# Performance work log

Hardware: AMD Instinct MI355X
Metric: run time of the kernel (lower is better)

Reference implementation:

```python
import jax, jax.numpy as jnp
from jax import lax

D_MODEL = 2048
BATCH = 1
SEQ = 16384
DEPTH = 4
DEC_BATCH = 4
DEC_SEQ = 8192

HEAD_DIM = 128
A_Q_HEADS = 4
A_KV_HEADS = 2
A_HALF_WINDOW = 128
B_GROUPS = ((128, 1), (512, 4), (2048, 16))
B_HEADS_PER_GROUP = 2
B_HEADS = B_HEADS_PER_GROUP * len(B_GROUPS)
C_Q_HEADS = 6
C_KV_HEADS = 2
C_BLOCK = 128
GRID_W = 64
ROPE_THETA = 10000.0
D_FF = 5632
N_BRANCH = 3
NORM_EPS = 1e-6
MASK_VALUE = -1e30

A_Q = A_Q_HEADS * HEAD_DIM
A_KV = A_KV_HEADS * HEAD_DIM
B_W = B_HEADS * HEAD_DIM
C_Q = C_Q_HEADS * HEAD_DIM
C_KV = C_KV_HEADS * HEAD_DIM
A_WIDTH = A_Q + 2 * A_KV
B_WIDTH = 3 * B_W
C_WIDTH = C_Q + 2 * C_KV
IN_WIDTH = A_WIDTH + B_WIDTH + C_WIDTH


def rms_norm(x, g):
    xf = x.astype(jnp.float32)
    y = xf * lax.rsqrt(jnp.mean(xf * xf, axis=-1, keepdims=True) + NORM_EPS)
    return (y * g.astype(jnp.float32)).astype(x.dtype)


def rope_angles(pos, dim):
    inv = ROPE_THETA ** (-jnp.arange(0, dim, 2, dtype=jnp.float32) / dim)
    return pos.astype(jnp.float32)[:, None] * inv[None, :]


def apply_rope(x, ang):
    cos = jnp.cos(ang)[None, :, None, :]
    sin = jnp.sin(ang)[None, :, None, :]
    xf = x.astype(jnp.float32)
    x1, x2 = jnp.split(xf, 2, axis=-1)
    out = jnp.concatenate([x1 * cos - x2 * sin, x2 * cos + x1 * sin], axis=-1)
    return out.astype(x.dtype)


def apply_axial_rope(x, ang_row, ang_col):
    half = HEAD_DIM // 2
    return jnp.concatenate([apply_rope(x[..., :half], ang_row), apply_rope(x[..., half:], ang_col)], axis=-1)


def swiglu(x, w_in, w_out):
    gate, up = jnp.split(x @ w_in, 2, axis=-1)
    return (jax.nn.silu(gate) * up) @ w_out


def banded_attention(q, k, v, half_window, sink=None):
    n, L, hkv, g, dh = q.shape
    blk = half_window
    nb = -(-L // blk)
    lp = nb * blk
    padq = lp - L
    qp = jnp.pad(q, ((0, 0), (0, padq), (0, 0), (0, 0), (0, 0)))
    kp = jnp.pad(k, ((0, 0), (blk, padq + blk), (0, 0), (0, 0)))
    vp = jnp.pad(v, ((0, 0), (blk, padq + blk), (0, 0), (0, 0)))
    qb = qp.reshape(n, nb, blk, hkv, g, dh)
    kb = kp.reshape(n, nb + 2, blk, hkv, dh)
    vb = vp.reshape(n, nb + 2, blk, hkv, dh)
    kw = jnp.concatenate([kb[:, :-2], kb[:, 1:-1], kb[:, 2:]], axis=2)
    vw = jnp.concatenate([vb[:, :-2], vb[:, 1:-1], vb[:, 2:]], axis=2)
    s = jnp.einsum('nbqhgd,nbkhd->nbhgqk', qb, kw, preferred_element_type=jnp.float32) * (dh ** -0.5)
    qpos = jnp.arange(nb)[:, None, None] * blk + jnp.arange(blk)[None, :, None]
    kpos = jnp.arange(nb)[:, None, None] * blk - blk + jnp.arange(3 * blk)[None, None, :]
    valid = (jnp.abs(qpos - kpos) <= half_window) & (kpos >= 0) & (kpos < L)
    s = jnp.where(valid[None, :, None, None], s, MASK_VALUE)
    lse = jax.nn.logsumexp(s, axis=-1)
    if sink is not None:
        lse = jnp.logaddexp(lse, sink.astype(jnp.float32)[None, None, :, :, None])
    p = jnp.exp(s - lse[..., None])
    out = jnp.einsum('nbhgqk,nbkhd->nbqhgd', p.astype(v.dtype), vw)
    out = out.reshape(n, lp, hkv, g, dh)[:, :L]
    lse = lse.transpose(0, 1, 4, 2, 3).reshape(n, lp, hkv, g)[:, :L]
    return out, lse


def mixer_a(q, k, v, sink, ang):
    b, s = q.shape[:2]
    q = apply_rope(q, ang)
    k = apply_rope(k, ang)
    q5 = q.reshape(b, s, A_KV_HEADS, A_Q_HEADS // A_KV_HEADS, HEAD_DIM)
    out, _ = banded_attention(q5, k, v, A_HALF_WINDOW, sink)
    return out.reshape(b, s, A_Q)


def mixer_b(q, k, v, ang):
    b, s = q.shape[:2]
    q = apply_rope(q, ang)
    k = apply_rope(k, ang)
    hpg = B_HEADS_PER_GROUP
    outs, lses = [], []
    for gi, (window, dil) in enumerate(B_GROUPS):
        sl = slice(gi * hpg, (gi + 1) * hpg)

        def to_residue(t):
            t = t[:, :, sl].reshape(b, s // dil, dil, hpg, HEAD_DIM).transpose(0, 2, 1, 3, 4)
            return t.reshape(b * dil, s // dil, hpg, HEAD_DIM)

        o, l = banded_attention(to_residue(q)[:, :, :, None], to_residue(k), to_residue(v), window // (2 * dil))
        o = o.reshape(b, dil, s // dil, hpg, HEAD_DIM).transpose(0, 2, 1, 3, 4).reshape(b, s, hpg, HEAD_DIM)
        l = l.reshape(b, dil, s // dil, hpg).transpose(0, 2, 1, 3).reshape(b, s, hpg)
        outs.append(o)
        lses.append(l)
    lse = jnp.stack(lses, axis=2)
    wts = jax.nn.softmax(lse, axis=2)
    o = jnp.stack(outs, axis=2) * wts[..., None].astype(q.dtype)
    return o.reshape(b, s, B_W)


def mixer_c(q, k, v, gq, gk, ang_row, ang_col):
    b, s = q.shape[:2]
    q = apply_axial_rope(rms_norm(q, gq), ang_row, ang_col)
    k = apply_axial_rope(rms_norm(k, gk), ang_row, ang_col)
    nb = s // C_BLOCK
    grp = C_Q_HEADS // C_KV_HEADS
    qblocks = q.reshape(b, nb, C_BLOCK, C_KV_HEADS, grp, HEAD_DIM).transpose(1, 0, 2, 3, 4, 5)
    scale = HEAD_DIM ** -0.5

    def attend(qblk):
        sc = jnp.einsum('bqhgd,bkhd->bhgqk', qblk, k, preferred_element_type=jnp.float32) * scale
        p = jax.nn.softmax(sc, axis=-1)
        return jnp.einsum('bhgqk,bkhd->bqhgd', p.astype(v.dtype), v)

    out = lax.map(attend, qblocks)
    return out.transpose(1, 0, 2, 3, 4, 5).reshape(b, s, C_Q)


def encoder_layer(x, g_ffn1, w_ffn1_in, w_ffn1_out, g_mix, w_in, a_sink, c_q_norm, c_k_norm,
                  w_branch, w_gate, b_gate, w_o, g_ffn2, w_ffn2_in, w_ffn2_out, ang, ang_row, ang_col):
    b, s, _ = x.shape
    h = x + 0.5 * swiglu(rms_norm(x, g_ffn1), w_ffn1_in, w_ffn1_out)
    u = rms_norm(h, g_mix)
    proj = u @ w_in
    o = 0
    def take(width, heads):
        return proj[..., o:o + width].reshape(b, s, heads, HEAD_DIM)
    qa = take(A_Q, A_Q_HEADS); o += A_Q
    ka = take(A_KV, A_KV_HEADS); o += A_KV
    va = take(A_KV, A_KV_HEADS); o += A_KV
    qb = take(B_W, B_HEADS); o += B_W
    kb = take(B_W, B_HEADS); o += B_W
    vb = take(B_W, B_HEADS); o += B_W
    qc = take(C_Q, C_Q_HEADS); o += C_Q
    kc = take(C_KV, C_KV_HEADS); o += C_KV
    vc = take(C_KV, C_KV_HEADS)
    ya = mixer_a(qa, ka, va, a_sink, ang)
    yb = mixer_b(qb, kb, vb, ang)
    yc = mixer_c(qc, kc, vc, c_q_norm, c_k_norm, ang_row, ang_col)
    br_a = ya @ w_branch[:A_Q]
    br_b = yb @ w_branch[A_Q:A_Q + B_W]
    br_c = yc @ w_branch[A_Q + B_W:]
    gates = jax.nn.sigmoid(u @ w_gate + b_gate).reshape(b, s, N_BRANCH, D_MODEL)
    merged = gates[:, :, 0] * br_a + gates[:, :, 1] * br_b + gates[:, :, 2] * br_c
    h = h + merged @ w_o
    return h + 0.5 * swiglu(rms_norm(h, g_ffn2), w_ffn2_in, w_ffn2_out)


def run_trunk(x, g_ffn1, w_ffn1_in, w_ffn1_out, g_mix, w_in, a_sink, c_q_norm, c_k_norm,
              w_branch, w_gate, b_gate, w_o, g_ffn2, w_ffn2_in, w_ffn2_out, g_final):
    s = x.shape[1]
    pos = jnp.arange(s)
    ang = rope_angles(pos, HEAD_DIM)
    rows = s // GRID_W
    row_id = jnp.repeat(jnp.arange(rows), GRID_W)
    col_id = jnp.tile(jnp.arange(GRID_W), rows)
    ang_row = rope_angles(row_id, HEAD_DIM // 2)
    ang_col = rope_angles(col_id, HEAD_DIM // 2)
    for l in range(DEPTH):
        x = encoder_layer(x, g_ffn1[l], w_ffn1_in[l], w_ffn1_out[l], g_mix[l], w_in[l], a_sink[l],
                          c_q_norm[l], c_k_norm[l], w_branch[l], w_gate[l], b_gate[l], w_o[l],
                          g_ffn2[l], w_ffn2_in[l], w_ffn2_out[l], ang, ang_row, ang_col)
    return rms_norm(x, g_final)


def setup_inputs(seed: int = 0) -> dict:
    key = jax.random.key(seed)
    ks = jax.random.split(key, 24)
    f32 = jnp.float32

    def nrm(k, shape, fan):
        return jax.random.normal(k, shape, f32) * (fan ** -0.5)

    def gain(k, shape):
        return 1.0 + 0.02 * jax.random.normal(k, shape, f32)

    w_branch = jnp.concatenate([
        nrm(ks[10], (DEPTH, A_Q, D_MODEL), A_Q),
        nrm(ks[11], (DEPTH, B_W, D_MODEL), B_W),
        nrm(ks[12], (DEPTH, C_Q, D_MODEL), C_Q)], axis=1)
    return {
        "x_prompt": jax.random.normal(ks[0], (BATCH, SEQ, D_MODEL), f32),
        "x_sample": jax.random.normal(ks[1], (DEC_BATCH, DEC_SEQ, D_MODEL), f32),
        "g_ffn1": gain(ks[2], (DEPTH, D_MODEL)),
        "w_ffn1_in": nrm(ks[3], (DEPTH, D_MODEL, 2 * D_FF), D_MODEL),
        "w_ffn1_out": nrm(ks[4], (DEPTH, D_FF, D_MODEL), D_FF),
        "g_mix": gain(ks[5], (DEPTH, D_MODEL)),
        "w_in": nrm(ks[6], (DEPTH, D_MODEL, IN_WIDTH), D_MODEL),
        "a_sink": 0.1 * jax.random.normal(ks[7], (DEPTH, A_KV_HEADS, A_Q_HEADS // A_KV_HEADS), f32),
        "c_q_norm": gain(ks[8], (DEPTH, HEAD_DIM)),
        "c_k_norm": gain(ks[9], (DEPTH, HEAD_DIM)),
        "w_branch": w_branch,
        "w_gate": nrm(ks[13], (DEPTH, D_MODEL, N_BRANCH * D_MODEL), D_MODEL),
        "b_gate": 0.1 * jax.random.normal(ks[14], (DEPTH, N_BRANCH * D_MODEL), f32),
        "w_o": nrm(ks[15], (DEPTH, D_MODEL, D_MODEL), D_MODEL),
        "g_ffn2": gain(ks[16], (DEPTH, D_MODEL)),
        "w_ffn2_in": nrm(ks[17], (DEPTH, D_MODEL, 2 * D_FF), D_MODEL),
        "w_ffn2_out": nrm(ks[18], (DEPTH, D_FF, D_MODEL), D_FF),
        "g_final": gain(ks[19], (D_MODEL,)),
    }


def reference(x_prompt, x_sample, g_ffn1, w_ffn1_in, w_ffn1_out, g_mix, w_in, a_sink, c_q_norm, c_k_norm,
              w_branch, w_gate, b_gate, w_o, g_ffn2, w_ffn2_in, w_ffn2_out, g_final):
    y_prompt = run_trunk(x_prompt, g_ffn1, w_ffn1_in, w_ffn1_out, g_mix, w_in, a_sink, c_q_norm, c_k_norm,
                         w_branch, w_gate, b_gate, w_o, g_ffn2, w_ffn2_in, w_ffn2_out, g_final)
    y_sample = run_trunk(x_sample, g_ffn1, w_ffn1_in, w_ffn1_out, g_mix, w_in, a_sink, c_q_norm, c_k_norm,
                         w_branch, w_gate, b_gate, w_o, g_ffn2, w_ffn2_in, w_ffn2_out, g_final)
    return (y_prompt, y_sample)
```

## Files before the change

### kernel.hip

```cpp
#include <hip/hip_runtime.h>
#include <cstdio>
#include <cstdint>

#define LAS __attribute__((address_space(3)))
#define GAS __attribute__((address_space(1)))
typedef unsigned short bf16_t;
typedef short bf16x8 __attribute__((ext_vector_type(8)));
typedef short s16x4 __attribute__((ext_vector_type(4)));
typedef float f32x2 __attribute__((ext_vector_type(2)));
typedef float f32x4 __attribute__((ext_vector_type(4)));
typedef float f32x16 __attribute__((ext_vector_type(16)));
typedef unsigned u32x2 __attribute__((ext_vector_type(2)));
typedef unsigned u32x4 __attribute__((ext_vector_type(4)));

constexpr int DM = 2048, DFF = 5632, DEPTH = 4, NSTEP = 2 * DEPTH;
constexpr int S_P = 16384, S_S = 8192;
constexpr int M = 49152;
constexpr int INW = 4608, GATEW = 6144, PGW = INW + GATEW, NFF2 = 2 * DFF;
constexpr int COL_QA = 0, COL_KA = 512, COL_VA = 768, COL_QB = 1024, COL_KB = 1792, COL_VB = 2560, COL_QC = 3328, COL_KC = 4096, COL_VC = 4352;
constexpr int YCOL_A = 0, YCOL_B = 512, YCOL_C = 1280;
constexpr float NORM_EPS = 1e-6f;

__device__ __forceinline__ unsigned cvt_pk_bf16(float lo, float hi) { unsigned r; asm volatile("v_cvt_pk_bf16_f32 %0, %1, %2" : "=v"(r) : "v"(lo), "v"(hi)); return r; }
__device__ __forceinline__ float bf_lo(unsigned w) { return __uint_as_float(w << 16); }
__device__ __forceinline__ float bf_hi(unsigned w) { return __uint_as_float(w & 0xffff0000u); }
__device__ __forceinline__ unsigned f2bf(float f) { unsigned u = __float_as_uint(f); return (u + 0x7fffu + ((u >> 16) & 1u)) >> 16; }
__device__ __forceinline__ unsigned pk2(float lo, float hi) { return f2bf(lo) | (f2bf(hi) << 16); }

namespace pg8 {
constexpr int BM = 256, BK = 64, HALF = 128, HTB = HALF * BK * 2, STAGE_BYTES = 8 * HTB, NXCD = 8, WGM = 8;
__host__ __device__ __forceinline__ int lds_byte(int r, int c) { const int st = (r >> 4) * 2 + (c >> 5), rr = r & 15, cc = c & 31, ob = rr * 64 + cc * 2; return st * 1024 + (ob ^ (((ob >> 9) & 1) << 5)); }
__host__ __device__ __forceinline__ void stage_rc(int b, int& R, int& C) { const int st = b / 1024, sb = b % 1024, swz = sb ^ (((sb >> 9) & 1) << 5); R = (st >> 1) * 16 + swz / 64; C = (st & 1) * 32 + (swz % 64) / 2; }
__host__ __device__ __forceinline__ int perm32(int rho) { const int n = rho >> 4, i = rho & 15; return 8 * (i >> 2) + 4 * n + (i & 3); }

struct Unit { int pm, pn, k0, nt, seg; };
struct StaticOrder {
    int nM, nN, nwg, G, c;
    __device__ void init(int M_, int N_, int G_, int c_) { nM = M_ / BM; nN = N_ / BM; nwg = nM * nN; G = G_; c = c_; }
    __device__ bool next(int i, int& pm, int& pn) const {
        const long L = (long)i * G + c; if (L >= nwg) return false;
        int wgid = (int)L; { const int q = nwg / NXCD, r = nwg % NXCD, xcd = wgid % NXCD, off = wgid / NXCD; wgid = (xcd < r ? xcd * (q + 1) : r * (q + 1) + (xcd - r) * q) + off; }
        const int nig = WGM * nN, gid = wgid / nig, fm = gid * WGM, gsz = (nM - fm) < WGM ? (nM - fm) : WGM;
        pm = fm + ((wgid % nig) % gsz); pn = (wgid % nig) / gsz; return true;
    }
};
struct PlainSched { StaticOrder so; int nt;
    __device__ __forceinline__ bool next(int i, Unit& u) const { u.k0 = 0; u.nt = nt; u.seg = 0; return so.next(i, u.pm, u.pn); } };
struct ChainSched { StaticOrder so;
    __device__ __forceinline__ bool next(int i, Unit& u) const { const int t = i / 3, sg = i - 3 * t; u.seg = sg; u.k0 = sg == 0 ? 0 : (sg == 1 ? 512 : 1280); u.nt = sg == 0 ? 8 : 12; return so.next(t, u.pm, u.pn); } };

typedef f32x4 Acc[2][2][4][2];

struct EpiSwiglu { static constexpr bool PERM = true, CHAIN = false; bf16_t* O;
    __device__ __forceinline__ void operator()(Acc& acc, const Unit& u, int wr, int wc, int fr, int fq) const {
        const int row0 = u.pm * BM + wr * 64 + fr, col0 = u.pn * HALF + wc * 32 + 8 * fq;
#pragma unroll
        for (int ai = 0; ai < 2; ++ai)
#pragma unroll
            for (int m = 0; m < 4; ++m) { bf16_t* rowp = O + (size_t)(row0 + ai * HALF + m * 16) * DFF + col0; float v[8];
#pragma unroll
                for (int n = 0; n < 2; ++n)
#pragma unroll
                    for (int j = 0; j < 4; ++j) { const float g = acc[ai][0][m][n][j], up = acc[ai][1][m][n][j];
                        const float e = __builtin_amdgcn_exp2f(g * -1.4426950408889634f); v[4 * n + j] = g * up * __builtin_amdgcn_rcpf(1.0f + e); }
                u32x4 w; w.x = cvt_pk_bf16(v[0], v[1]); w.y = cvt_pk_bf16(v[2], v[3]); w.z = cvt_pk_bf16(v[4], v[5]); w.w = cvt_pk_bf16(v[6], v[7]);
                *(u32x4*)rowp = w; }
    }
};
struct EpiResid { static constexpr bool PERM = false, CHAIN = false; const float* r0; const float* r1; int split; float* out; float alpha;
    __device__ __forceinline__ void operator()(Acc& acc, const Unit& u, int wr, int wc, int fr, int fq) const {
        const int rowt = u.pm * BM; const float* rb = rowt < split ? r0 + (size_t)rowt * DM : r1 + (size_t)(rowt - split) * DM;
        const int rloc = wr * 64 + fr, col0 = u.pn * BM + wc * 32 + 4 * fq; float* ob = out + (size_t)rowt * DM;
#pragma unroll
        for (int ai = 0; ai < 2; ++ai)
#pragma unroll
            for (int m = 0; m < 4; ++m) { const size_t off = (size_t)(rloc + ai * HALF + m * 16) * DM + col0;
#pragma unroll
                for (int bj = 0; bj < 2; ++bj)
#pragma unroll
                    for (int n = 0; n < 2; ++n) { const f32x4 r = *(const f32x4*)(rb + off + bj * HALF + n * 16); *(f32x4*)(ob + off + bj * HALF + n * 16) = r + acc[ai][bj][m][n] * alpha; }
                asm volatile("" ::: "memory"); }
    }
};
struct EpiProjGate { static constexpr bool PERM = true, CHAIN = false; bf16_t* proj; bf16_t* gates; const float* bias;
    __device__ __forceinline__ void operator()(Acc& acc, const Unit& u, int wr, int wc, int fr, int fq) const {
        const int row0 = u.pm * BM + wr * 64 + fr; const bool isg = u.pn >= INW / BM;
        const int col0 = (isg ? (u.pn - INW / BM) * BM : u.pn * BM) + wc * 32 + 8 * fq;
        bf16_t* base = isg ? gates : proj; const int ldc = isg ? GATEW : INW;
        f32x4 bv[2][2];
#pragma unroll
        for (int bj = 0; bj < 2; ++bj)
#pragma unroll
            for (int n = 0; n < 2; ++n) bv[bj][n] = isg ? *(const f32x4*)(bias + col0 + bj * HALF + 4 * n) : (f32x4){0.f, 0.f, 0.f, 0.f};
#pragma unroll
        for (int ai = 0; ai < 2; ++ai)
#pragma unroll
            for (int m = 0; m < 4; ++m) { bf16_t* rowp = base + (size_t)(row0 + ai * HALF + m * 16) * ldc + col0;
#pragma unroll
                for (int bj = 0; bj < 2; ++bj) { f32x4 v0 = acc[ai][bj][m][0] + bv[bj][0], v1 = acc[ai][bj][m][1] + bv[bj][1];
                    if (isg) {
#pragma unroll
                        for (int j = 0; j < 4; ++j) { v0[j] = __builtin_amdgcn_rcpf(1.0f + __builtin_amdgcn_exp2f(v0[j] * -1.4426950408889634f)); v1[j] = __builtin_amdgcn_rcpf(1.0f + __builtin_amdgcn_exp2f(v1[j] * -1.4426950408889634f)); } }
                    u32x4 w; w.x = cvt_pk_bf16(v0[0], v0[1]); w.y = cvt_pk_bf16(v0[2], v0[3]); w.z = cvt_pk_bf16(v1[0], v1[1]); w.w = cvt_pk_bf16(v1[2], v1[3]);
                    *(u32x4*)(rowp + bj * HALF) = w; } }
    }
};
struct EpiBranch { static constexpr bool PERM = true, CHAIN = true; const bf16_t* gates; bf16_t* O;
    __device__ __forceinline__ void operator()(Acc& acc, const Unit& u, int wr, int wc, int fr, int fq) const {
        const int row0 = u.pm * BM + wr * 64 + fr, col0 = u.pn * BM + wc * 32 + 8 * fq; const int seg = u.seg;
        const int no = seg == 0 ? 0 : (seg == 1 ? DM : 2 * DM), dofs = seg == 2 ? 2 * DM : no + DM;
#pragma unroll
        for (int ai = 0; ai < 2; ++ai)
#pragma unroll
            for (int m = 0; m < 4; ++m) { const size_t row = (size_t)(row0 + ai * HALF + m * 16);
#pragma unroll
                for (int bj = 0; bj < 2; ++bj) { const bf16_t* gp = gates + row * GATEW + col0 + bj * HALF;
                    const u32x4 gn = *(const u32x4*)(gp + no); float s[8];
                    s[0] = bf_lo(gn.x); s[1] = bf_hi(gn.x); s[2] = bf_lo(gn.y); s[3] = bf_hi(gn.y); s[4] = bf_lo(gn.z); s[5] = bf_hi(gn.z); s[6] = bf_lo(gn.w); s[7] = bf_hi(gn.w);
                    if (seg != 2) { const u32x4 gd = *(const u32x4*)(gp + dofs); float d[8];
                        d[0] = bf_lo(gd.x); d[1] = bf_hi(gd.x); d[2] = bf_lo(gd.y); d[3] = bf_hi(gd.y); d[4] = bf_lo(gd.z); d[5] = bf_hi(gd.z); d[6] = bf_lo(gd.w); d[7] = bf_hi(gd.w);
#pragma unroll
                        for (int j = 0; j < 8; ++j) s[j] = s[j] * __builtin_amdgcn_rcpf(fmaxf(d[j], 1e-30f));
                    }
#pragma unroll
                    for (int j = 0; j < 4; ++j) { acc[ai][bj][m][0][j] *= s[j]; acc[ai][bj][m][1][j] *= s[4 + j]; }
                    if (seg == 2) { const f32x4 v0 = acc[ai][bj][m][0], v1 = acc[ai][bj][m][1];
                        u32x4 w; w.x = cvt_pk_bf16(v0[0], v0[1]); w.y = cvt_pk_bf16(v0[2], v0[3]); w.z = cvt_pk_bf16(v1[0], v1[1]); w.w = cvt_pk_bf16(v1[2], v1[3]);
                        *(u32x4*)(O + row * DM + col0 + bj * HALF) = w; } }
                asm volatile("" ::: "memory"); }
    }
};

template <class Epi, class Sched>
__device__ __forceinline__ void gemm_phase(LAS unsigned char* lds, const bf16_t* Ag, const bf16_t* Btg, const int Kp, const Sched& S, const Epi& E) {
    int tid = threadIdx.x; asm volatile("" : "+v"(tid));
    const int wid = __builtin_amdgcn_readfirstlane(tid >> 6), lane = tid & 63, wr = wid >> 2, wc = wid & 3, fr = lane & 15, fq = lane >> 4;
    unsigned voffA[2], voffB[2];
#pragma unroll
    for (int i = 0; i < 2; ++i) { int R, C; stage_rc(tid * 16 + i * 8192, R, C); const int Rb = Epi::PERM ? ((R & ~31) + perm32(R & 31)) : R;
        voffA[i] = (unsigned)(R * Kp + C) * 2u; voffB[i] = (unsigned)(Rb * Kp + C) * 2u; }
    const size_t kstep = (size_t)(BK * 2);
    const size_t hstep = (size_t)HALF * Kp * 2;
    const size_t tstep = 2 * hstep;
    const unsigned ldsw = (unsigned)wid * 1024u;
    const int aoff = lds_byte(wr * 64 + fr, fq * 8), boff = lds_byte(wc * 32 + fr, fq * 8);
#define PG8_SA(b, h) (((b) * 2 + (h)) * HTB)
#define PG8_SB(b, h) ((4 + (b) * 2 + (h)) * HTB)
#define PG8_STAGE(bufoff, gbase, voff) do { _Pragma("unroll") for (int _i = 0; _i < 2; ++_i) \
        __builtin_amdgcn_global_load_lds((const unsigned*)((const char*)(gbase) + (voff)[_i]), (LAS unsigned*)(lds + (bufoff) + ldsw + _i * 8192), 16, 0, 0); } while (0)
#define PG8_LDA(dst, b, h) do { _Pragma("unroll") for (int m = 0; m < 4; ++m) _Pragma("unroll") for (int k = 0; k < 2; ++k) dst[m][k] = *(const LAS bf16x8*)(lds + PG8_SA(b, h) + aoff + m * 2048 + k * 1024); } while (0)
#define PG8_LDB(dst, b, h) do { _Pragma("unroll") for (int n = 0; n < 2; ++n) _Pragma("unroll") for (int k = 0; k < 2; ++k) dst[n][k] = *(const LAS bf16x8*)(lds + PG8_SB(b, h) + boff + n * 2048 + k * 1024); } while (0)
#define PG8_MMA(ai, bj, At, Bt) do { __builtin_amdgcn_s_setprio(1); _Pragma("unroll") for (int m = 0; m < 4; ++m) _Pragma("unroll") for (int n = 0; n < 2; ++n) _Pragma("unroll") for (int k = 0; k < 2; ++k) \
        acc[ai][bj][m][n] = __builtin_amdgcn_mfma_f32_16x16x32_bf16(Bt[n][k], At[m][k], acc[ai][bj][m][n], 0, 0, 0); __builtin_amdgcn_s_setprio(0); } while (0)
#define PG8_WAIT_V(n) asm volatile("s_waitcnt vmcnt(" #n ")" ::: "memory")
#define PG8_WAIT_L(n) asm volatile("s_waitcnt lgkmcnt(" #n ")" ::: "memory")
#define PG8_BAR __builtin_amdgcn_s_barrier()
#define PG8_SCHED __builtin_amdgcn_sched_barrier(0)
    Unit cur, nxt; int ui = 0;
    if (!S.next(0, cur)) return;
    Acc acc;
#pragma unroll
    for (int a = 0; a < 2; ++a)
#pragma unroll
        for (int b = 0; b < 2; ++b)
#pragma unroll
            for (int m = 0; m < 4; ++m)
#pragma unroll
                for (int n = 0; n < 2; ++n) acc[a][b][m][n] = (f32x4){0.f, 0.f, 0.f, 0.f};
    bf16x8 At[4][2], B0[2][2], B1[2][2];
    const char* cA = (const char*)Ag + (size_t)cur.pm * tstep + (size_t)cur.k0 * 2; const char* cB = (const char*)Btg + (size_t)cur.pn * tstep + (size_t)cur.k0 * 2;
    PG8_STAGE(PG8_SB(0, 0), cB, voffB); PG8_STAGE(PG8_SB(0, 1), cB + hstep, voffB); PG8_STAGE(PG8_SA(0, 0), cA, voffA); PG8_STAGE(PG8_SA(0, 1), cA + hstep, voffA);
    if (wr == 1) PG8_BAR;
    PG8_WAIT_V(2); PG8_BAR;
    PG8_STAGE(PG8_SB(1, 0), cB + kstep, voffB); PG8_STAGE(PG8_SA(1, 0), cA + kstep, voffA); PG8_STAGE(PG8_SB(1, 1), cB + hstep + kstep, voffB);
    PG8_WAIT_V(6); PG8_BAR;
    for (;;) {
        const bool has_next = S.next(ui + 1, nxt);
        const char* nA = has_next ? (const char*)Ag + (size_t)nxt.pm * tstep + (size_t)nxt.k0 * 2 : cA; const char* nB = has_next ? (const char*)Btg + (size_t)nxt.pn * tstep + (size_t)nxt.k0 * 2 : cB;
        const int nt = cur.nt;
        for (int t = 0; t < nt; t += 2) {
            const bool last = (t == nt - 2);
            const char* a1 = cA + (size_t)(t + 1) * kstep;
// ... 288 lines not shown
    }
    __syncthreads();
}

__device__ __forceinline__ float wave_sum(float v) {
#pragma unroll
    for (int o = 1; o < 64; o <<= 1) v += __shfl_xor(v, o);
    return v;
}
__device__ __forceinline__ void transpose_item(const float* W, int K, int N, bf16_t* WT, int k0, int n0, int drow, LAS float* scr, int lane) {
#pragma unroll 8
    for (int i = 0; i < 32; ++i) { const int kk = 2 * i + (lane >> 5); scr[kk * 33 + (lane & 31)] = W[(size_t)(k0 + kk) * N + n0 + (lane & 31)]; }
    LDS_WAIT(); asm volatile("" ::: "memory");
    const int c = lane & 7;
#pragma unroll
    for (int j = 0; j < 4; ++j) { const int n = (lane >> 3) + 8 * j; const LAS float* s = scr + (8 * c) * 33 + n;
        u32x4 o; o.x = pk2(s[0 * 33], s[1 * 33]); o.y = pk2(s[2 * 33], s[3 * 33]); o.z = pk2(s[4 * 33], s[5 * 33]); o.w = pk2(s[6 * 33], s[7 * 33]);
        *(GAS u32x4*)(WT + (size_t)(drow + n) * K + k0 + 8 * c) = o; }
    LDS_WAIT(); asm volatile("" ::: "memory");
}
__device__ __forceinline__ void sincos_d(double a, float& s, float& c) {
    const double q = rint(a * 0.63661977236758134308);
    double y = fma(-q, 1.5707963267948966192, a); y = fma(-q, 6.123233995736766e-17, y);
    const double y2 = y * y;
    double sp = 1.0 / 6227020800.0; sp = fma(sp, y2, -1.0 / 39916800.0); sp = fma(sp, y2, 1.0 / 362880.0); sp = fma(sp, y2, -1.0 / 5040.0); sp = fma(sp, y2, 1.0 / 120.0); sp = fma(sp, y2, -1.0 / 6.0); sp = fma(sp, y2, 1.0);
    const double sy = y * sp;
    double cp = -1.0 / 87178291200.0; cp = fma(cp, y2, 1.0 / 479001600.0); cp = fma(cp, y2, -1.0 / 3628800.0); cp = fma(cp, y2, 1.0 / 40320.0); cp = fma(cp, y2, -1.0 / 720.0); cp = fma(cp, y2, 1.0 / 24.0); cp = fma(cp, y2, -0.5); cp = fma(cp, y2, 1.0);
    const int k = (int)q & 3;
    const double ss = (k & 1) ? cp : sy, cc = (k & 1) ? sy : cp;
    s = (float)((k & 2) ? -ss : ss); c = (float)(((k + 1) & 2) ? -cc : cc);
}

struct Args { const float* in[18]; float* out; unsigned char* ws; int ph_lo, ph_hi; };
constexpr int PH_PER_STEP = 10, PH_FINAL = NSTEP * PH_PER_STEP, PH_END = PH_FINAL + 1;

__global__ void __launch_bounds__(NWAVES * 64, 2) fwd_kernel(Args args) {
    extern __shared__ __attribute__((aligned(16))) unsigned char lds[];
    LAS unsigned char* ldsl = (LAS unsigned char*)lds;
    volatile LAS unsigned* MISC = (volatile LAS unsigned*)(ldsl + MISC_OFF);
    const int G = gridDim.x; const int bx = blockIdx.x;
    const int vcu = (G % 8 == 0) ? (bx % 8) * (G / 8) + bx / 8 : bx;
    unsigned char* ws = args.ws;
    gu32* ctl = (gu32*)(ws + WS_CTL);
    for (int u = threadIdx.x; u < (LDS_BYTES - LDSCTL_OFF) / 4; u += NWAVES * 64) ((LAS unsigned*)(ldsl + LDSCTL_OFF))[u] = 0u;
    __syncthreads();
    const int lo = args.ph_lo, hi = args.ph_hi;
    const bool one_launch = (hi - lo) > 1;
    XcdBarrier bar; bar.bar = (unsigned*)(ctl + CW_BAR); bar.x = 0; bar.st = nullptr;
    if (one_launch) bar = xcd_barrier_post((unsigned*)(ctl + CW_BAR), MISC + 8);
    bool first = true;
#ifndef PH_MASK
#define PH_MASK 0xFFFF
#endif
#define PHASE_BEGIN(p) if (((PH_MASK >> ((p) == PH_FINAL ? 10 : (p) % PH_PER_STEP)) & 1) && lo <= (p) && (p) < hi) { if (!first) xcd_barrier(bar); first = false;
#define PHASE_END }

    const float* xp = args.in[0]; const float* xs = args.in[1];
    float* out = args.out;
    f32x2* rope = (f32x2*)(ws + WS_ROPE); f32x2* ropex = (f32x2*)(ws + WS_ROPEX);
    float* lseb = (float*)(ws + WS_LSE);
    bf16_t* U = (bf16_t*)(ws + WS_U); bf16_t* Y = (bf16_t*)(ws + WS_Y);
    bf16_t* ACT = (bf16_t*)(ws + WS_BIG); bf16_t* PROJ = (bf16_t*)(ws + WS_PROJ); bf16_t* GATES = (bf16_t*)(ws + WS_GATES);
    bf16_t* Wb = (bf16_t*)(ws + WS_W);
    const int NGW = G * NWAVES;
#define LOCAL_IDS int tid = threadIdx.x; asm volatile("" : "+v"(tid)); const int lane = tid & 63, wave = __builtin_amdgcn_readfirstlane(tid >> 6), gw = vcu * NWAVES + wave; (void)lane; (void)gw;

    if (lo == 0) {
        int tid = threadIdx.x; asm volatile("" : "+v"(tid));
        const int gt = vcu * NWAVES * 64 + tid, NGT = G * NWAVES * 64;
        for (int e = gt; e < S_P * 64 + 256 * 32; e += NGT) {
            const bool ax = e >= S_P * 64; const int ee = ax ? e - S_P * 64 : e; const int pos = ax ? ee >> 5 : ee >> 6, i = ax ? ee & 31 : ee & 63;
            const double base = ax ? 0.7498942093324559 : 0.8659643233600653; double inv = 1.0; double bp = base; int ii = i;
            for (int b = 0; b < 6; ++b) { if (ii & 1) inv *= bp; bp *= bp; ii >>= 1; }
            float sn, cs; sincos_d((double)pos * inv, sn, cs);
            (ax ? ropex : rope)[ee] = (f32x2){cs, sn};
        }
    }
    for (int s = 0; s < NSTEP; ++s) {
        const int l = s >> 1, which = s & 1, pb = s * PH_PER_STEP;
        PHASE_BEGIN(pb + 0)
            LOCAL_IDS
            if (which == 0) {
                LAS float* scr = (LAS float*)(ldsl + RING_OFF + wave * 16384);
                constexpr int I_FIN = (DM / 64) * (NFF2 / 32), I_FOUT = (DFF / 64) * (DM / 32), I_IN = (DM / 64) * (INW / 32), I_GT = (DM / 64) * (GATEW / 32), I_SQ = (DM / 64) * (DM / 32);
                constexpr int NITEMS = 2 * I_FIN + 2 * I_FOUT + I_IN + I_GT + 2 * I_SQ;
                const float* w_f1in = args.in[3] + (size_t)l * DM * NFF2; const float* w_f1out = args.in[4] + (size_t)l * DFF * DM;
                const float* w_in = args.in[6] + (size_t)l * DM * INW; const float* w_br = args.in[10] + (size_t)l * DM * DM;
                const float* w_gt = args.in[11] + (size_t)l * DM * GATEW; const float* w_o = args.in[13] + (size_t)l * DM * DM;
                const float* w_f2in = args.in[15] + (size_t)l * DM * NFF2; const float* w_f2out = args.in[16] + (size_t)l * DFF * DM;
                for (int it = gw; it < NITEMS; it += NGW) {
                    int r = it;
                    if (r < 2 * I_FIN) { const bool sec = r >= I_FIN; if (sec) r -= I_FIN; const int nblk = NFF2 / 32, kb = r / nblk, nb = r % nblk, n0 = nb * 32;
                        const int half = n0 >= DFF ? 1 : 0, rem = n0 - half * DFF, drow = (rem >> 7) * 256 + half * 128 + (rem & 127);
                        transpose_item(sec ? w_f2in : w_f1in, DM, NFF2, (bf16_t*)((char*)Wb + (sec ? WO_F2IN : WO_F1IN)), kb * 64, n0, drow, scr, lane); continue; }
                    r -= 2 * I_FIN;
                    if (r < 2 * I_FOUT) { const bool sec = r >= I_FOUT; if (sec) r -= I_FOUT; const int nblk = DM / 32, kb = r / nblk, nb = r % nblk;
                        transpose_item(sec ? w_f2out : w_f1out, DFF, DM, (bf16_t*)((char*)Wb + (sec ? WO_F2OUT : WO_F1OUT)), kb * 64, nb * 32, nb * 32, scr, lane); continue; }
                    r -= 2 * I_FOUT;
                    if (r < I_IN) { const int nblk = INW / 32, kb = r / nblk, nb = r % nblk;
                        transpose_item(w_in, DM, INW, (bf16_t*)((char*)Wb + WO_PG), kb * 64, nb * 32, nb * 32, scr, lane); continue; }
                    r -= I_IN;
                    if (r < I_GT) { const int nblk = GATEW / 32, kb = r / nblk, nb = r % nblk;
                        transpose_item(w_gt, DM, GATEW, (bf16_t*)((char*)Wb + WO_PG), kb * 64, nb * 32, INW + nb * 32, scr, lane); continue; }
                    r -= I_GT;
                    { const bool sec = r >= I_SQ; if (sec) r -= I_SQ; const int nblk = DM / 32, kb = r / nblk, nb = r % nblk;
                        transpose_item(sec ? w_o : w_br, DM, DM, (bf16_t*)((char*)Wb + (sec ? WO_WO : WO_BR)), kb * 64, nb * 32, nb * 32, scr, lane); }
                }
            }
            {
                const float* g = (which == 0 ? args.in[2] : args.in[14]) + (size_t)l * DM;
                f32x4 gv[8];
#pragma unroll
                for (int j = 0; j < 8; ++j) gv[j] = ((const f32x4*)g)[lane + 64 * j];
                for (int m = gw; m < M; m += NGW) {
                    const float* xrow = (s == 0) ? (m < S_P ? xp + (size_t)m * DM : xs + (size_t)(m - S_P) * DM) : out + (size_t)m * DM;
                    const GAS f32x4* xr = (const GAS f32x4*)xrow + lane; f32x4 v[8]; float ss = 0.f;
#pragma unroll
                    for (int j = 0; j < 8; ++j) { v[j] = xr[64 * j]; ss += (v[j].x * v[j].x + v[j].y * v[j].y) + (v[j].z * v[j].z + v[j].w * v[j].w); }
                    const float rstd = 1.0f / sqrtf(wave_sum(ss) * (1.0f / DM) + NORM_EPS);
                    GAS u32x2* o8 = (GAS u32x2*)(U + (size_t)m * DM) + lane;
#pragma unroll
                    for (int j = 0; j < 8; ++j) { const f32x4 y = v[j] * rstd * gv[j]; o8[64 * j] = (u32x2){cvt_pk_bf16(y.x, y.y), cvt_pk_bf16(y.z, y.w)}; }
                }
            }
        PHASE_END
        PHASE_BEGIN(pb + 1)
            pg8::PlainSched S; S.so.init(M, NFF2, G, bx); S.nt = DM / 64;
            pg8::EpiSwiglu E{ACT};
            pg8::gemm_phase<pg8::EpiSwiglu, pg8::PlainSched>(ldsl + RING_OFF, U, (const bf16_t*)((char*)Wb + (which ? WO_F2IN : WO_F1IN)), DM, S, E);
        PHASE_END
        PHASE_BEGIN(pb + 2)
            pg8::PlainSched S; S.so.init(M, DM, G, bx); S.nt = DFF / 64;
            pg8::EpiResid E{s == 0 ? xp : out, s == 0 ? xs : out + (size_t)S_P * DM, S_P, out, 0.5f};
            pg8::gemm_phase<pg8::EpiResid, pg8::PlainSched>(ldsl + RING_OFF, ACT, (const bf16_t*)((char*)Wb + (which ? WO_F2OUT : WO_F1OUT)), DFF, S, E);
        PHASE_END
        if (which == 0) {
        PHASE_BEGIN(pb + 3)
            LOCAL_IDS
            const float* g = args.in[5] + (size_t)l * DM;
            f32x4 gv[8];
#pragma unroll
            for (int j = 0; j < 8; ++j) gv[j] = ((const f32x4*)g)[lane + 64 * j];
            for (int m = gw; m < M; m += NGW) {
                const GAS f32x4* xr = (const GAS f32x4*)(out + (size_t)m * DM) + lane; f32x4 v[8]; float ss = 0.f;
#pragma unroll
                for (int j = 0; j < 8; ++j) { v[j] = xr[64 * j]; ss += (v[j].x * v[j].x + v[j].y * v[j].y) + (v[j].z * v[j].z + v[j].w * v[j].w); }
                const float rstd = 1.0f / sqrtf(wave_sum(ss) * (1.0f / DM) + NORM_EPS);
                GAS u32x2* o8 = (GAS u32x2*)(U + (size_t)m * DM) + lane;
#pragma unroll
                for (int j = 0; j < 8; ++j) { const f32x4 y = v[j] * rstd * gv[j]; o8[64 * j] = (u32x2){cvt_pk_bf16(y.x, y.y), cvt_pk_bf16(y.z, y.w)}; }
            }
        PHASE_END
        PHASE_BEGIN(pb + 4)
            pg8::PlainSched S; S.so.init(M, PGW, G, bx); S.nt = DM / 64;
            pg8::EpiProjGate E{PROJ, GATES, args.in[12] + (size_t)l * GATEW};
            pg8::gemm_phase<pg8::EpiProjGate, pg8::PlainSched>(ldsl + RING_OFF, U, (const bf16_t*)((char*)Wb + WO_PG), DM, S, E);
        PHASE_END
        PHASE_BEGIN(pb + 5)
            LOCAL_IDS
            const float* gq = args.in[8] + (size_t)l * 128; const float* gk = args.in[9] + (size_t)l * 128;
            const int e1x = (lane >> 5) * 64 + (lane & 31), e2x = e1x + 32;
            const float gq1 = gq[e1x], gq2 = gq[e2x], gk1 = gk[e1x], gk2 = gk[e2x];
            for (int m = gw; m < M; m += NGW) {
                const int pos = m < S_P ? m : (m & (S_S - 1));
                const f32x2 cs = rope[pos * 64 + lane];
                const int idx = (lane >> 5) ? (pos & 63) : (pos >> 6);
                const f32x2 cx = ropex[idx * 32 + (lane & 31)];
                bf16_t* row = PROJ + (size_t)m * INW;
#pragma unroll 6
                for (int hh = 0; hh < 18; ++hh) {
                    bf16_t* hp = row + (hh < 6 ? hh * 128 : COL_QB + (hh - 6) * 128);
                    const float x1 = __uint_as_float((unsigned)hp[lane] << 16), x2 = __uint_as_float((unsigned)hp[lane + 64] << 16);
                    hp[lane] = (bf16_t)f2bf(x1 * cs.x - x2 * cs.y); hp[lane + 64] = (bf16_t)f2bf(x2 * cs.x + x1 * cs.y);
                }
#pragma unroll 4
                for (int hh = 0; hh < 8; ++hh) {
                    bf16_t* hp = row + COL_QC + hh * 128;
                    const float x1 = __uint_as_float((unsigned)hp[e1x] << 16), x2 = __uint_as_float((unsigned)hp[e2x] << 16);
                    const float rstd = 1.0f / sqrtf(wave_sum(x1 * x1 + x2 * x2) * (1.0f / 128.0f) + NORM_EPS);
                    const float y1 = x1 * rstd * (hh < 6 ? gq1 : gk1), y2 = x2 * rstd * (hh < 6 ? gq2 : gk2);
                    hp[e1x] = (bf16_t)f2bf(y1 * cx.x - y2 * cx.y); hp[e2x] = (bf16_t)f2bf(y2 * cx.x + y1 * cx.y);
                }
            }
        PHASE_END
        PHASE_BEGIN(pb + 6)
            char* alds = (char*)lds + RING_OFF;
            att::Band nob{0, 0, 0, 0, -1e30f, 0.f, nullptr, 0};
            for (int v = vcu; v < 256; v += G) {
                const bool pr = v < 128;
                const int nun = pr ? 3 : 6, x = (v - 128) >> 5, qb = pr ? (v & 63) : (v & 31);
                for (int r6 = 0; r6 < nun; ++r6) {
                    const int pair = x * 2 + r6 / 3, sq = pair >> 1, kvh = pr ? (v >> 6) : (pair & 1), h = kvh * 3 + (r6 % 3);
                    const size_t sb = pr ? 0 : (size_t)S_P + (size_t)sq * S_S, r0 = sb + (size_t)qb * 256;
                    att::attn_body<false>(PROJ + r0 * INW + COL_QC + h * 128, PROJ + sb * INW + COL_KC + kvh * 128, PROJ + sb * INW + COL_VC + kvh * 128, Y + r0 * DM + YCOL_C + h * 128, INW, INW, DM, pr ? S_P / 64 : S_S / 64, nob, alds);
                }
            }
            const float* sink = args.in[7] + (size_t)l * 4;
            for (int u = vcu; u < 768 + 1152; u += G) {
                const bool isA = u < 768; const int ub = u - 768;
                const int hh = isA ? (u & 3) : ub % 6, blk = isA ? (u >> 2) : ub / 6, dil = isA ? 1 : (hh < 2 ? 1 : (hh < 4 ? 4 : 16));
                const int R0 = blk * 256; const int sb = R0 < S_P ? 0 : S_P + ((R0 - S_P) / S_S) * S_S, Ls = R0 < S_P ? S_P : S_S;
                const int bis = (R0 - sb) / 256, L = Ls / dil, nbr = L / 256, res = bis / nbr, i0 = (bis - res * nbr) * 256;
                const size_t t0 = (size_t)sb + res + (size_t)i0 * dil;
                att::Band bd; bd.i0 = i0; bd.L = L; bd.hw = isA ? 128 : 64; bd.tlo = i0 / 64 - (isA ? 2 : 1); bd.m0 = isA ? sink[hh] * (1.0f / att::SCALE) : -1e30f; bd.l0 = isA ? 1.0f : 0.f;
                bd.lse = isA ? nullptr : lseb + t0 * 8 + hh; bd.lse_ld = (long)8 * dil;
                const bf16_t* pb_ = PROJ + ((size_t)sb + res) * INW;
                const int cq = isA ? COL_QA + hh * 128 : COL_QB + hh * 128, ck = isA ? COL_KA + (hh >> 1) * 128 : COL_KB + hh * 128, cv = isA ? COL_VA + (hh >> 1) * 128 : COL_VB + hh * 128;
                att::attn_body<true>(PROJ + t0 * INW + cq, pb_ + ck, pb_ + cv, Y + t0 * DM + (isA ? YCOL_A : YCOL_B) + hh * 128, (long)INW * dil, (long)INW * dil, (long)DM * dil, isA ? 8 : 6, bd, alds);
            }
        PHASE_END
        PHASE_BEGIN(pb + 7)
            LOCAL_IDS
            for (int m = gw; m < M; m += NGW) {
                const float* lp = lseb + (size_t)m * 8;
                const f32x4 l03 = *(const f32x4*)lp; const f32x2 l45 = *(const f32x2*)(lp + 4);
                const int j = lane >> 5;
                const float a = j ? l03.y : l03.x, b = j ? l03.w : l03.z, c = j ? l45.y : l45.x, mx = fmaxf(a, fmaxf(b, c));
                const float ea = __expf(a - mx), eb = __expf(b - mx), ec = __expf(c - mx), inv = 1.0f / (ea + eb + ec);
                const float w0 = ea * inv, w1 = eb * inv, w2 = ec * inv;
                GAS u32x2* yp = (GAS u32x2*)(Y + (size_t)m * DM + YCOL_B);
#pragma unroll
                for (int k = 0; k < 3; ++k) { const int uu = lane + 64 * k;
                    const float sc = k == 0 ? w0 : (k == 1 ? w1 : w2);
                    const u32x2 v = yp[uu]; yp[uu] = (u32x2){cvt_pk_bf16(bf_lo(v.x) * sc, bf_hi(v.x) * sc), cvt_pk_bf16(bf_lo(v.y) * sc, bf_hi(v.y) * sc)}; }
            }
        PHASE_END
        PHASE_BEGIN(pb + 8)
            pg8::ChainSched S; S.so.init(M, DM, G, bx);
            pg8::EpiBranch E{GATES, U};
            pg8::gemm_phase<pg8::EpiBranch, pg8::ChainSched>(ldsl + RING_OFF, Y, (const bf16_t*)((char*)Wb + WO_BR), DM, S, E);
        PHASE_END
        PHASE_BEGIN(pb + 9)
            pg8::PlainSched S; S.so.init(M, DM, G, bx); S.nt = DM / 64;
            pg8::EpiResid E{out, out + (size_t)S_P * DM, S_P, out, 1.0f};
            pg8::gemm_phase<pg8::EpiResid, pg8::PlainSched>(ldsl + RING_OFF, U, (const bf16_t*)((char*)Wb + WO_WO), DM, S, E);
        PHASE_END
        }
    }
    PHASE_BEGIN(PH_FINAL)
        LOCAL_IDS
        const float* g = args.in[17];
        f32x4 gv[8];
#pragma unroll
        for (int j = 0; j < 8; ++j) gv[j] = ((const f32x4*)g)[lane + 64 * j];
        for (int m = gw; m < M; m += NGW) {
            GAS f32x4* xr = (GAS f32x4*)(out + (size_t)m * DM) + lane; f32x4 v[8]; float ss = 0.f;
#pragma unroll
            for (int j = 0; j < 8; ++j) { v[j] = xr[64 * j]; ss += (v[j].x * v[j].x + v[j].y * v[j].y) + (v[j].z * v[j].z + v[j].w * v[j].w); }
            const float rstd = 1.0f / sqrtf(wave_sum(ss) * (1.0f / DM) + NORM_EPS);
#pragma unroll
            for (int j = 0; j < 8; ++j) xr[64 * j] = v[j] * rstd * gv[j];
        }
    PHASE_END
#undef PHASE_BEGIN
#undef PHASE_END
}

#ifndef N_LAUNCH_MODE
#define N_LAUNCH_MODE 1
#endif
extern "C" void kernel_launch(void* const* d_in, const int* in_sizes, int n_in, void* d_out, int out_size, void* d_ws, size_t ws_size, hipStream_t stream) {
    static int grid = 0;
    if (grid == 0) {
        if (n_in != 18 || out_size != M * DM || ws_size < WS_END) { fprintf(stderr, "kernel_launch: unexpected shapes: n_in %d out %d ws %zu (need %zu)\n", n_in, out_size, ws_size, (size_t)WS_END); grid = -1; return; }
        int dev = 0, cus = 0, per_cu = 0;
        if (hipGetDevice(&dev) != hipSuccess || hipDeviceGetAttribute(&cus, hipDeviceAttributeMultiprocessorCount, dev) != hipSuccess) { grid = -1; return; }
        if (hipFuncSetAttribute((const void*)fwd_kernel, hipFuncAttributeMaxDynamicSharedMemorySize, LDS_BYTES) != hipSuccess) { fprintf(stderr, "kernel_launch: hipFuncSetAttribute failed\n"); grid = -1; return; }
        if (hipOccupancyMaxActiveBlocksPerMultiprocessor(&per_cu, (const void*)fwd_kernel, NWAVES * 64, LDS_BYTES) != hipSuccess || per_cu < 1)
            fprintf(stderr, "kernel_launch: note: occupancy query reports %d workgroups per CU\n", per_cu);
        (void)hipGetLastError();
        grid = cus < 256 ? cus : 256;
    }
    if (grid < 0) return;
    if (hipMemsetAsync((char*)d_ws + WS_CTL, 0, CTL_ZERO_BYTES, stream) != hipSuccess) return;
    Args a{};
    for (int i = 0; i < 18; ++i) a.in[i] = (const float*)d_in[i];
    a.out = (float*)d_out; a.ws = (unsigned char*)d_ws;
#if N_LAUNCH_MODE == 1
    a.ph_lo = 0; a.ph_hi = PH_END;
    hipLaunchKernelGGL(fwd_kernel, dim3(grid), dim3(NWAVES * 64), LDS_BYTES, stream, a);
#else
    for (int s = 0; s < NSTEP; ++s)
        for (int p = 0; p < PH_PER_STEP; ++p) { if ((s & 1) && p >= 3) continue; a.ph_lo = s * PH_PER_STEP + p; a.ph_hi = a.ph_lo + 1;
            hipLaunchKernelGGL(fwd_kernel, dim3(grid), dim3(NWAVES * 64), LDS_BYTES, stream, a); }
    a.ph_lo = PH_FINAL; a.ph_hi = PH_END;
    hipLaunchKernelGGL(fwd_kernel, dim3(grid), dim3(NWAVES * 64), LDS_BYTES, stream, a);
#endif
// ... 4 lines not shown
```

Before: 41.86 ms.

## Rework residual and branch epilogues, tune group-M swizzle, add phase-repeat probe

The residual epilogue now uses a DPP lane swap so each lane writes two full rows of contiguous float4s, and it issues all residual loads before the stores. The branch epilogue prefetches the gate and denominator loads for a whole half-tile before doing the math. The group-M swizzle width becomes a per-phase parameter, set to 4 for the N=2048 GEMMs and 8 for the wide ones. A REP_MASK probe harness can replay phases with neutralised effects; it defaults to off, but it wraps every phase in a loop and adds extra epilogue fields.

```diff
diff --git a/kernel.hip b/kernel.hip
--- a/kernel.hip
+++ b/kernel.hip
@@ -1,6 +1,10 @@
 #include <hip/hip_runtime.h>
 #include <cstdio>
 #include <cstdint>
+#define PROBE_MODE 3
+#ifndef REP_MASK
+#define REP_MASK 0
+#endif
 
 #define LAS __attribute__((address_space(3)))
 #define GAS __attribute__((address_space(1)))
@@ -28,15 +32,15 @@
 __device__ __forceinline__ unsigned pk2(float lo, float hi) { return f2bf(lo) | (f2bf(hi) << 16); }
 
 namespace pg8 {
-constexpr int BM = 256, BK = 64, HALF = 128, HTB = HALF * BK * 2, STAGE_BYTES = 8 * HTB, NXCD = 8, WGM = 8;
+constexpr int BM = 256, BK = 64, HALF = 128, HTB = HALF * BK * 2, STAGE_BYTES = 8 * HTB, NXCD = 8;
 __host__ __device__ __forceinline__ int lds_byte(int r, int c) { const int st = (r >> 4) * 2 + (c >> 5), rr = r & 15, cc = c & 31, ob = rr * 64 + cc * 2; return st * 1024 + (ob ^ (((ob >> 9) & 1) << 5)); }
 __host__ __device__ __forceinline__ void stage_rc(int b, int& R, int& C) { const int st = b / 1024, sb = b % 1024, swz = sb ^ (((sb >> 9) & 1) << 5); R = (st >> 1) * 16 + swz / 64; C = (st & 1) * 32 + (swz % 64) / 2; }
 __host__ __device__ __forceinline__ int perm32(int rho) { const int n = rho >> 4, i = rho & 15; return 8 * (i >> 2) + 4 * n + (i & 3); }
 
 struct Unit { int pm, pn, k0, nt, seg; };
 struct StaticOrder {
-    int nM, nN, nwg, G, c;
-    __device__ void init(int M_, int N_, int G_, int c_) { nM = M_ / BM; nN = N_ / BM; nwg = nM * nN; G = G_; c = c_; }
+    int nM, nN, nwg, G, c, WGM;
+    __device__ void init(int M_, int N_, int G_, int c_, int wgm) { nM = M_ / BM; nN = N_ / BM; nwg = nM * nN; G = G_; c = c_; WGM = wgm; }
     __device__ bool next(int i, int& pm, int& pn) const {
         const long L = (long)i * G + c; if (L >= nwg) return false;
         int wgid = (int)L; { const int q = nwg / NXCD, r = nwg % NXCD, xcd = wgid % NXCD, off = wgid / NXCD; wgid = (xcd < r ? xcd * (q + 1) : r * (q + 1) + (xcd - r) * q) + off; }
@@ -67,19 +71,33 @@
                 *(u32x4*)rowp = w; }
     }
 };
-struct EpiResid { static constexpr bool PERM = false, CHAIN = false; const float* r0; const float* r1; int split; float* out; float alpha;
+__device__ __forceinline__ f32x4 dpp_xor1(f32x4 v) { f32x4 r;
+#pragma unroll
+    for (int j = 0; j < 4; ++j) r[j] = __int_as_float(__builtin_amdgcn_mov_dpp(__float_as_int(v[j]), 0xB1, 0xF, 0xF, true));
+    return r; }
+struct EpiResid { static constexpr bool PERM = false, CHAIN = false; const float* r0; const float* r1; int split; float* out; float alpha; int mode; float* scratch;
     __device__ __forceinline__ void operator()(Acc& acc, const Unit& u, int wr, int wc, int fr, int fq) const {
+        if (REP_MASK && mode == 1) return;
         const int rowt = u.pm * BM; const float* rb = rowt < split ? r0 + (size_t)rowt * DM : r1 + (size_t)(rowt - split) * DM;
-        const int rloc = wr * 64 + fr, col0 = u.pn * BM + wc * 32 + 4 * fq; float* ob = out + (size_t)rowt * DM;
-#pragma unroll
-        for (int ai = 0; ai < 2; ++ai)
+        const int odd = fr & 1;
+        const int rloc = wr * 64 + (fr & ~1), col0 = u.pn * BM + wc * 32 + 4 * fq + 16 * odd; float* ob = out + (size_t)rowt * DM;
+#pragma unroll
+        for (int ai = 0; ai < 2; ++ai) {
+            f32x4 r[4][2][2];
 #pragma unroll
             for (int m = 0; m < 4; ++m) { const size_t off = (size_t)(rloc + ai * HALF + m * 16) * DM + col0;
 #pragma unroll
                 for (int bj = 0; bj < 2; ++bj)
 #pragma unroll
-                    for (int n = 0; n < 2; ++n) { const f32x4 r = *(const f32x4*)(rb + off + bj * HALF + n * 16); *(f32x4*)(ob + off + bj * HALF + n * 16) = r + acc[ai][bj][m][n] * alpha; }
-                asm volatile("" ::: "memory"); }
+                    for (int x = 0; x < 2; ++x) r[m][bj][x] = *(const f32x4*)(rb + off + bj * HALF + (size_t)x * DM); }
+#pragma unroll
+            for (int m = 0; m < 4; ++m) { const size_t off = (size_t)(rloc + ai * HALF + m * 16) * DM + col0;
+#pragma unroll
+                for (int bj = 0; bj < 2; ++bj) { const f32x4 a0 = acc[ai][bj][m][0], a1 = acc[ai][bj][m][1];
+                    const f32x4 rcv = dpp_xor1(odd ? a0 : a1);
+                    const f32x4 vx = odd ? rcv : a0, vy = odd ? a1 : rcv;
+                    *(f32x4*)(ob + off + bj * HALF) = r[m][bj][0] + vx * alpha; *(f32x4*)(ob + off + bj * HALF + DM) = r[m][bj][1] + vy * alpha; } }
+            asm volatile("" ::: "memory"); }
     }
 };
 struct EpiProjGate { static constexpr bool PERM = true, CHAIN = false; bf16_t* proj; bf16_t* gates; const float* bias;
@@ -110,15 +128,20 @@
         const int row0 = u.pm * BM + wr * 64 + fr, col0 = u.pn * BM + wc * 32 + 8 * fq; const int seg = u.seg;
         const int no = seg == 0 ? 0 : (seg == 1 ? DM : 2 * DM), dofs = seg == 2 ? 2 * DM : no + DM;
 #pragma unroll
-        for (int ai = 0; ai < 2; ++ai)
+        for (int ai = 0; ai < 2; ++ai) {
+            u32x4 gn[4][2], gd[4][2];
+#pragma unroll
+            for (int m = 0; m < 4; ++m)
+#pragma unroll
+                for (int bj = 0; bj < 2; ++bj) { const bf16_t* gp = gates + (size_t)(row0 + ai * HALF + m * 16) * GATEW + col0 + bj * HALF;
+                    gn[m][bj] = *(const u32x4*)(gp + no); if (seg != 2) gd[m][bj] = *(const u32x4*)(gp + dofs); else gd[m][bj] = (u32x4){0u, 0u, 0u, 0u}; }
 #pragma unroll
             for (int m = 0; m < 4; ++m) { const size_t row = (size_t)(row0 + ai * HALF + m * 16);
 #pragma unroll
-                for (int bj = 0; bj < 2; ++bj) { const bf16_t* gp = gates + row * GATEW + col0 + bj * HALF;
-                    const u32x4 gn = *(const u32x4*)(gp + no); float s[8];
-                    s[0] = bf_lo(gn.x); s[1] = bf_hi(gn.x); s[2] = bf_lo(gn.y); s[3] = bf_hi(gn.y); s[4] = bf_lo(gn.z); s[5] = bf_hi(gn.z); s[6] = bf_lo(gn.w); s[7] = bf_hi(gn.w);
-                    if (seg != 2) { const u32x4 gd = *(const u32x4*)(gp + dofs); float d[8];
-                        d[0] = bf_lo(gd.x); d[1] = bf_hi(gd.x); d[2] = bf_lo(gd.y); d[3] = bf_hi(gd.y); d[4] = bf_lo(gd.z); d[5] = bf_hi(gd.z); d[6] = bf_lo(gd.w); d[7] = bf_hi(gd.w);
+                for (int bj = 0; bj < 2; ++bj) { const u32x4 a = gn[m][bj]; float s[8];
+                    s[0] = bf_lo(a.x); s[1] = bf_hi(a.x); s[2] = bf_lo(a.y); s[3] = bf_hi(a.y); s[4] = bf_lo(a.z); s[5] = bf_hi(a.z); s[6] = bf_lo(a.w); s[7] = bf_hi(a.w);
+                    if (seg != 2) { const u32x4 b = gd[m][bj]; float d[8];
+                        d[0] = bf_lo(b.x); d[1] = bf_hi(b.x); d[2] = bf_lo(b.y); d[3] = bf_hi(b.y); d[4] = bf_lo(b.z); d[5] = bf_hi(b.z); d[6] = bf_lo(b.w); d[7] = bf_hi(b.w);
 #pragma unroll
                         for (int j = 0; j < 8; ++j) s[j] = s[j] * __builtin_amdgcn_rcpf(fmaxf(d[j], 1e-30f));
                     }
@@ -126,8 +149,8 @@
                     for (int j = 0; j < 4; ++j) { acc[ai][bj][m][0][j] *= s[j]; acc[ai][bj][m][1][j] *= s[4 + j]; }
                     if (seg == 2) { const f32x4 v0 = acc[ai][bj][m][0], v1 = acc[ai][bj][m][1];
                         u32x4 w; w.x = cvt_pk_bf16(v0[0], v0[1]); w.y = cvt_pk_bf16(v0[2], v0[3]); w.z = cvt_pk_bf16(v1[0], v1[1]); w.w = cvt_pk_bf16(v1[2], v1[3]);
-                        *(u32x4*)(O + row * DM + col0 + bj * HALF) = w; } }
-                asm volatile("" ::: "memory"); }
+                        *(u32x4*)(O + row * DM + col0 + bj * HALF) = w; } } }
+            asm volatile("" ::: "memory"); }
     }
 };
 
@@ -522,8 +545,9 @@
 #ifndef PH_MASK
 #define PH_MASK 0xFFFF
 #endif
-#define PHASE_BEGIN(p) if (((PH_MASK >> ((p) == PH_FINAL ? 10 : (p) % PH_PER_STEP)) & 1) && lo <= (p) && (p) < hi) { if (!first) xcd_barrier(bar); first = false;
-#define PHASE_END }
+#define PHASE_BEGIN(p) if (((PH_MASK >> ((p) == PH_FINAL ? 10 : (p) % PH_PER_STEP)) & 1) && lo <= (p) && (p) < hi) { if (!first) xcd_barrier(bar); first = false; \
+    for (int rep_ = 0; rep_ <= ((REP_MASK >> ((p) == PH_FINAL ? 10 : (p) % PH_PER_STEP)) & 1); ++rep_) {
+#define PHASE_END } }
 
     const float* xp = args.in[0]; const float* xs = args.in[1];
     float* out = args.out;
@@ -595,13 +619,13 @@
             }
         PHASE_END
         PHASE_BEGIN(pb + 1)
-            pg8::PlainSched S; S.so.init(M, NFF2, G, bx); S.nt = DM / 64;
+            pg8::PlainSched S; S.so.init(M, NFF2, G, bx, 8); S.nt = DM / 64;
             pg8::EpiSwiglu E{ACT};
             pg8::gemm_phase<pg8::EpiSwiglu, pg8::PlainSched>(ldsl + RING_OFF, U, (const bf16_t*)((char*)Wb + (which ? WO_F2IN : WO_F1IN)), DM, S, E);
         PHASE_END
         PHASE_BEGIN(pb + 2)
-            pg8::PlainSched S; S.so.init(M, DM, G, bx); S.nt = DFF / 64;
-            pg8::EpiResid E{s == 0 ? xp : out, s == 0 ? xs : out + (size_t)S_P * DM, S_P, out, 0.5f};
+            pg8::PlainSched S; S.so.init(M, DM, G, bx, 4); S.nt = DFF / 64;
+            pg8::EpiResid E{s == 0 ? xp : out, s == 0 ? xs : out + (size_t)S_P * DM, S_P, out, rep_ == ((REP_MASK >> 2) & 1) ? 0.5f : 0.f, rep_ == ((REP_MASK >> 2) & 1) ? 0 : PROBE_MODE, (float*)(ws + WS_BIG)};
             pg8::gemm_phase<pg8::EpiResid, pg8::PlainSched>(ldsl + RING_OFF, ACT, (const bf16_t*)((char*)Wb + (which ? WO_F2OUT : WO_F1OUT)), DFF, S, E);
         PHASE_END
         if (which == 0) {
@@ -622,7 +646,7 @@
             }
         PHASE_END
         PHASE_BEGIN(pb + 4)
-            pg8::PlainSched S; S.so.init(M, PGW, G, bx); S.nt = DM / 64;
+            pg8::PlainSched S; S.so.init(M, PGW, G, bx, 8); S.nt = DM / 64;
             pg8::EpiProjGate E{PROJ, GATES, args.in[12] + (size_t)l * GATEW};
             pg8::gemm_phase<pg8::EpiProjGate, pg8::PlainSched>(ldsl + RING_OFF, U, (const bf16_t*)((char*)Wb + WO_PG), DM, S, E);
         PHASE_END
@@ -631,6 +655,7 @@
             const float* gq = args.in[8] + (size_t)l * 128; const float* gk = args.in[9] + (size_t)l * 128;
             const int e1x = (lane >> 5) * 64 + (lane & 31), e2x = e1x + 32;
             const float gq1 = gq[e1x], gq2 = gq[e2x], gk1 = gk[e1x], gk2 = gk[e2x];
+            const float pz = rep_ == ((REP_MASK >> 5) & 1) ? 1.f : 0.f, pk = 1.f - pz;
             for (int m = gw; m < M; m += NGW) {
                 const int pos = m < S_P ? m : (m & (S_S - 1));
                 const f32x2 cs = rope[pos * 64 + lane];
@@ -641,7 +666,7 @@
                 for (int hh = 0; hh < 18; ++hh) {
                     bf16_t* hp = row + (hh < 6 ? hh * 128 : COL_QB + (hh - 6) * 128);
                     const float x1 = __uint_as_float((unsigned)hp[lane] << 16), x2 = __uint_as_float((unsigned)hp[lane + 64] << 16);
-                    hp[lane] = (bf16_t)f2bf(x1 * cs.x - x2 * cs.y); hp[lane + 64] = (bf16_t)f2bf(x2 * cs.x + x1 * cs.y);
+                    hp[lane] = (bf16_t)f2bf(REP_MASK ? pk * x1 + pz * (x1 * cs.x - x2 * cs.y) : x1 * cs.x - x2 * cs.y); hp[lane + 64] = (bf16_t)f2bf(REP_MASK ? pk * x2 + pz * (x2 * cs.x + x1 * cs.y) : x2 * cs.x + x1 * cs.y);
                 }
 #pragma unroll 4
                 for (int hh = 0; hh < 8; ++hh) {
@@ -649,7 +674,7 @@
                     const float x1 = __uint_as_float((unsigned)hp[e1x] << 16), x2 = __uint_as_float((unsigned)hp[e2x] << 16);
                     const float rstd = 1.0f / sqrtf(wave_sum(x1 * x1 + x2 * x2) * (1.0f / 128.0f) + NORM_EPS);
                     const float y1 = x1 * rstd * (hh < 6 ? gq1 : gk1), y2 = x2 * rstd * (hh < 6 ? gq2 : gk2);
-                    hp[e1x] = (bf16_t)f2bf(y1 * cx.x - y2 * cx.y); hp[e2x] = (bf16_t)f2bf(y2 * cx.x + y1 * cx.y);
+                    hp[e1x] = (bf16_t)f2bf(REP_MASK ? pk * x1 + pz * (y1 * cx.x - y2 * cx.y) : y1 * cx.x - y2 * cx.y); hp[e2x] = (bf16_t)f2bf(REP_MASK ? pk * x2 + pz * (y2 * cx.x + y1 * cx.y) : y2 * cx.x + y1 * cx.y);
                 }
             }
         PHASE_END
@@ -691,18 +716,18 @@
                 GAS u32x2* yp = (GAS u32x2*)(Y + (size_t)m * DM + YCOL_B);
 #pragma unroll
                 for (int k = 0; k < 3; ++k) { const int uu = lane + 64 * k;
-                    const float sc = k == 0 ? w0 : (k == 1 ? w1 : w2);
+                    float sc = k == 0 ? w0 : (k == 1 ? w1 : w2); if (REP_MASK && rep_ != ((REP_MASK >> 7) & 1)) sc = 1.0f;
                     const u32x2 v = yp[uu]; yp[uu] = (u32x2){cvt_pk_bf16(bf_lo(v.x) * sc, bf_hi(v.x) * sc), cvt_pk_bf16(bf_lo(v.y) * sc, bf_hi(v.y) * sc)}; }
             }
         PHASE_END
         PHASE_BEGIN(pb + 8)
-            pg8::ChainSched S; S.so.init(M, DM, G, bx);
+            pg8::ChainSched S; S.so.init(M, DM, G, bx, 4);
             pg8::EpiBranch E{GATES, U};
             pg8::gemm_phase<pg8::EpiBranch, pg8::ChainSched>(ldsl + RING_OFF, Y, (const bf16_t*)((char*)Wb + WO_BR), DM, S, E);
         PHASE_END
         PHASE_BEGIN(pb + 9)
-            pg8::PlainSched S; S.so.init(M, DM, G, bx); S.nt = DM / 64;
-            pg8::EpiResid E{out, out + (size_t)S_P * DM, S_P, out, 1.0f};
+            pg8::PlainSched S; S.so.init(M, DM, G, bx, 4); S.nt = DM / 64;
+            pg8::EpiResid E{out, out + (size_t)S_P * DM, S_P, out, rep_ == ((REP_MASK >> 9) & 1) ? 1.0f : 0.f, rep_ == ((REP_MASK >> 9) & 1) ? 0 : PROBE_MODE, (float*)(ws + WS_BIG)};
             pg8::gemm_phase<pg8::EpiResid, pg8::PlainSched>(ldsl + RING_OFF, U, (const bf16_t*)((char*)Wb + WO_WO), DM, S, E);
         PHASE_END
         }
```

After: 41.03 ms. 1.02x faster.
